# Optimization experiments

Hardware: AMD Instinct MI355X
Metric: run time of the kernel (lower is better)

Reference implementation:

```python
import jax, jax.numpy as jnp
from jax import lax
import numpy as np

D_MODEL = 1024
BATCH = 16
SEQ = 2048
DEPTH = 4

GRID_W = 64
CTX_LEN = 256

MLA_HEADS = 8
MLA_Q_LORA = 384
MLA_KV_LORA = 256
MLA_NOPE = 64
MLA_ROPE = 32
MLA_V = 64
MLA_WIDTH = MLA_HEADS * MLA_V
ROPE_BASE = 10000.0
Q_BLOCK = 128

CONV_WIDTH = 512
CONV_K = 3

RW_HEADS = 8
RW_HEAD = 64
RW_WIDTH = RW_HEADS * RW_HEAD
RW_DECAY_LORA = 64
RW_ICLR_LORA = 64
RW_GATE_LORA = 128
RW_GN_EPS = 64e-5
RW_IN = 3 * RW_WIDTH + 2 * RW_DECAY_LORA + 2 * RW_ICLR_LORA + RW_GATE_LORA

N_BRANCH = 3
IN_SPLITS = (MLA_Q_LORA, MLA_KV_LORA, MLA_ROPE, CONV_WIDTH, CONV_WIDTH, CONV_WIDTH, RW_IN, N_BRANCH * D_MODEL)
D_IN = MLA_Q_LORA + MLA_KV_LORA + MLA_ROPE + 3 * CONV_WIDTH + RW_IN + N_BRANCH * D_MODEL

D_FF = -(-(8 * D_MODEL) // (3 * 256)) * 256

LN_EPS = 1e-5
RMS_EPS = 1e-6


F32 = jnp.float32


def _split(x, sizes):
    offs = np.cumsum(sizes)[:-1].tolist()
    return jnp.split(x, offs, axis=-1)


def layer_norm(x, g, b):
    xf = x.astype(F32)
    mu = jnp.mean(xf, -1, keepdims=True)
    var = jnp.mean(jnp.square(xf - mu), -1, keepdims=True)
    return ((xf - mu) * lax.rsqrt(var + LN_EPS) * g + b).astype(x.dtype)


def rms_norm(x, g):
    xf = x.astype(F32)
    return (xf * lax.rsqrt(jnp.mean(jnp.square(xf), -1, keepdims=True) + RMS_EPS) * g).astype(x.dtype)


def modulate(x, shift, scale):
    return x * (1.0 + scale) + shift


def axial_rope_angles(seq_len):
    rows = seq_len // GRID_W
    row = jnp.repeat(jnp.arange(rows), GRID_W).astype(F32)
    col = jnp.tile(jnp.arange(GRID_W), rows).astype(F32)
    axis_dim = MLA_ROPE // 2
    inv = ROPE_BASE ** (-jnp.arange(0, axis_dim, 2, dtype=F32) / axis_dim)
    return row[:, None] * inv, col[:, None] * inv


def _rot(x, ang):
    x1, x2 = jnp.split(x, 2, axis=-1)
    cos, sin = jnp.cos(ang).astype(x.dtype), jnp.sin(ang).astype(x.dtype)
    return jnp.concatenate([x1 * cos - x2 * sin, x1 * sin + x2 * cos], axis=-1)


def axial_rope(x, ang_row, ang_col):
    extra = (1,) * (x.ndim - 3)
    ar = ang_row.reshape(ang_row.shape[0], *extra, ang_row.shape[-1])
    ac = ang_col.reshape(ang_col.shape[0], *extra, ang_col.shape[-1])
    xr, xc = jnp.split(x, 2, axis=-1)
    return jnp.concatenate([_rot(xr, ar), _rot(xc, ac)], axis=-1)


def mla_project(cq, ckv, krope, q_norm, w_uq, kv_norm, w_ukv, angles):
    B, T, _ = cq.shape
    q = (rms_norm(cq, q_norm) @ w_uq).reshape(B, T, MLA_HEADS, MLA_NOPE + MLA_ROPE)
    kv = (rms_norm(ckv, kv_norm) @ w_ukv).reshape(B, T, MLA_HEADS, MLA_NOPE + MLA_V)
    q_nope, q_rope = q[..., :MLA_NOPE], q[..., MLA_NOPE:]
    k_nope, v = kv[..., :MLA_NOPE], kv[..., MLA_NOPE:]
    if angles is not None:
        q_rope = axial_rope(q_rope, *angles)
        krope = axial_rope(krope, *angles)
    k_rope = jnp.broadcast_to(krope[:, :, None, :], (B, T, MLA_HEADS, MLA_ROPE))
    return (jnp.concatenate([q_nope, q_rope], -1), jnp.concatenate([k_nope, k_rope], -1), v)


def attention(q, k, v):
    s = jnp.einsum('bqhd,bkhd->bhqk', q, k, preferred_element_type=F32) * (MLA_NOPE + MLA_ROPE) ** -0.5
    p = jax.nn.softmax(s, axis=-1).astype(v.dtype)
    return jnp.einsum('bhqk,bkhd->bqhd', p, v)


def blocked_attention(q, k, v):
    B, T, H, D = q.shape
    nb = T // Q_BLOCK
    qb = q.reshape(B, nb, Q_BLOCK, H, D).swapaxes(0, 1)
    ob = lax.map(lambda qi: attention(qi, k, v), qb)
    return ob.swapaxes(0, 1).reshape(B, T, H * v.shape[-1])


def _pad_seq(u):
    return jnp.pad(u, ((0, 0), (1, 1), (0, 0)))


def short_conv(h, gate_b, gate_c, w):
    up = _pad_seq(gate_c * h)
    return gate_b * (up[:, :-2] * w[0] + up[:, 1:-1] * w[1] + up[:, 2:] * w[2])


def _heads(t):
    return t.reshape(*t.shape[:-1], RW_HEADS, RW_HEAD)


def rwkv_features(part, mu, w0, w_up, a0, a_up, g_up, k_k, k_a):
    B, T, _ = part.shape
    up = _pad_seq(part)
    part = part + (0.5 * (up[:, :-2] + up[:, 2:]) - part) * mu
    r, k, v, wd, ad, gd = _split(part, (RW_WIDTH, RW_WIDTH, RW_WIDTH, 2 * RW_DECAY_LORA, 2 * RW_ICLR_LORA, RW_GATE_LORA))
    wd = wd.reshape(B, T, 2, RW_DECAY_LORA)
    ad = ad.reshape(B, T, 2, RW_ICLR_LORA)
    w_log = -jax.nn.softplus(-(w0 + jnp.einsum('btzl,zlc->btzc', jnp.tanh(wd), w_up))) - 0.5
    decay = jnp.exp(-jnp.exp(w_log.astype(F32)))
    a = jax.nn.sigmoid(a0 + jnp.einsum('btzl,zlc->btzc', ad, a_up))
    g = jax.nn.sigmoid(gd) @ g_up
    kkf = _heads(k * k_k).astype(F32)
    kk = kkf * lax.rsqrt(jnp.maximum(jnp.sum(jnp.square(kkf), -1, keepdims=True), 1e-24))
    k_dir = k[:, :, None, :] * (1.0 + (a - 1.0) * k_a)
    return (r, k, v, g, kk, decay, a, k_dir)


def wkv_scan(state, r, w, k, v, kk, a, reverse):
    xs = tuple(jnp.moveaxis(t.astype(F32), 1, 0) for t in (r, w, k, v, kk, a))

    def step(S, inp):
        r_t, w_t, k_t, v_t, kk_t, a_t = inp
        s_kk = jnp.einsum('bhvk,bhk->bhv', S, kk_t)
        S = S * w_t[:, :, None, :] - s_kk[..., None] * (kk_t * a_t)[:, :, None, :] + v_t[..., None] * k_t[:, :, None, :]
        return S, jnp.einsum('bhvk,bhk->bhv', S, r_t)

    S, ys = lax.scan(step, state, xs, reverse=reverse)
    return S, jnp.moveaxis(ys, 0, 1)


def wkv_direction(state, feats, z, reverse):
    r, k, v, g, kk, decay, a, k_dir = feats
    return wkv_scan(state, _heads(r), _heads(decay[:, :, z]), _heads(k_dir[:, :, z]), _heads(v), kk,
                    _heads(a[:, :, z]), reverse)


def rwkv_readout(y, feats, r_k, gn_g, gn_b):
    r, k, v, g = feats[:4]
    B, T = r.shape[:2]
    mu = jnp.mean(y, -1, keepdims=True)
    var = jnp.mean(jnp.square(y - mu), -1, keepdims=True)
    yn = ((y - mu) * lax.rsqrt(var + RW_GN_EPS)).reshape(B, T, RW_WIDTH) * gn_g + gn_b
    bonus = jnp.sum(_heads(r * k * r_k).astype(F32), -1, keepdims=True) * _heads(v).astype(F32)
    return ((yn + bonus.reshape(B, T, RW_WIDTH)) * g).astype(r.dtype)


def gated_merge(gate_logits, br_a, br_b, br_c):
    gates = jax.nn.sigmoid(gate_logits).reshape(*gate_logits.shape[:-1], N_BRANCH, D_MODEL)
    return gates[..., 0, :] * br_a + gates[..., 1, :] * br_b + gates[..., 2, :] * br_c


def swiglu(h, w13, w2):
    u, gt = jnp.split(h @ w13, 2, axis=-1)
    return (jax.nn.silu(u) * gt) @ w2


def setup_inputs(seed: int = 0) -> dict:
    key = jax.random.key(seed)
    ks = iter(jax.random.split(key, 40))
    L, D = DEPTH, D_MODEL
    beta = (8.0 * DEPTH) ** -0.25

    def nrm(shape, scale):
        return jax.random.normal(next(ks), shape, F32) * scale

    return {
        "x": nrm((BATCH, SEQ, D), 1.0),
        "c": nrm((BATCH, D), 1.0),
        "ctx": nrm((BATCH, CTX_LEN, D), 1.0),
        "c_ctx": nrm((D,), 1.0),
        "mod_w": nrm((L, D, 6 * D), 0.5 * D ** -0.5),
        "mod_b": nrm((L, 6 * D), 0.02),
        "w_in": nrm((L, D, D_IN), D ** -0.5),
        "q_norm": 1.0 + nrm((L, MLA_Q_LORA), 0.02),
        "w_uq": nrm((L, MLA_Q_LORA, MLA_HEADS * (MLA_NOPE + MLA_ROPE)), MLA_Q_LORA ** -0.5),
        "kv_norm": 1.0 + nrm((L, MLA_KV_LORA), 0.02),
        "w_ukv": nrm((L, MLA_KV_LORA, MLA_HEADS * (MLA_NOPE + MLA_V)), MLA_KV_LORA ** -0.5),
        "w_o_attn": nrm((L, MLA_WIDTH, D), MLA_WIDTH ** -0.5),
        "conv_w": nrm((L, CONV_K, CONV_WIDTH), CONV_K ** -0.5),
        "w_o_conv": nrm((L, CONV_WIDTH, D), CONV_WIDTH ** -0.5),
        "rw_mu": jax.random.uniform(next(ks), (L, RW_IN), F32),
        "rw_w0": jax.random.uniform(next(ks), (L, 2, RW_WIDTH), F32, -6.0, 1.0),
        "rw_w_up": nrm((L, 2, RW_DECAY_LORA, RW_WIDTH), 0.1),
        "rw_a0": nrm((L, 2, RW_WIDTH), 0.5),
        "rw_a_up": nrm((L, 2, RW_ICLR_LORA, RW_WIDTH), RW_ICLR_LORA ** -0.5),
        "rw_g_up": nrm((L, RW_GATE_LORA, RW_WIDTH), RW_GATE_LORA ** -0.5),
        "rw_k_k": 0.85 + nrm((L, RW_WIDTH), 0.02),
        "rw_k_a": 1.0 + nrm((L, RW_WIDTH), 0.02),
        "rw_r_k": nrm((L, RW_WIDTH), 0.1),
        "rw_gn_g": 1.0 + nrm((L, RW_WIDTH), 0.02),
        "rw_gn_b": nrm((L, RW_WIDTH), 0.02),
        "w_o_rwkv": nrm((L, RW_WIDTH, D), RW_WIDTH ** -0.5),
        "w_out": nrm((L, D, D), beta * D ** -0.5),
        "ln1_g": 1.0 + nrm((L, D), 0.02),
        "ln1_b": nrm((L, D), 0.02),
        "ffn_w13": nrm((L, D, 2 * D_FF), D ** -0.5),
        "ffn_w2": nrm((L, D_FF, D), beta * D_FF ** -0.5),
        "ln2_g": 1.0 + nrm((L, D), 0.02),
        "ln2_b": nrm((L, D), 0.02),
    }


def reference(x, c, ctx, c_ctx, mod_w, mod_b, w_in, q_norm, w_uq, kv_norm, w_ukv, w_o_attn,
              conv_w, w_o_conv, rw_mu, rw_w0, rw_w_up, rw_a0, rw_a_up, rw_g_up, rw_k_k, rw_k_a,
              rw_r_k, rw_gn_g, rw_gn_b, w_o_rwkv, w_out, ln1_g, ln1_b, ffn_w13, ffn_w2, ln2_g, ln2_b):
    B, T, _ = x.shape
    angles = axial_rope_angles(T)
    alpha = (2.0 * DEPTH) ** 0.25
    s_lat = jax.nn.silu(c)
    s_ctx = jax.nn.silu(c_ctx)
    xc = ctx
    for l in range(DEPTH):
        last = l == DEPTH - 1
        sh1, sc1, g1, sh2, sc2, g2 = jnp.split((s_lat @ mod_w[l] + mod_b[l])[:, None, :], 6, axis=-1)
        csh1, csc1, cg1, csh2, csc2, cg2 = jnp.split(s_ctx @ mod_w[l] + mod_b[l], 6, axis=-1)

        cq_l, ckv_l, kr_l, ch_l, cb_l, cc_l, rw_l, gt_l = _split(modulate(x, sh1, sc1) @ w_in[l], IN_SPLITS)
        cq_c, ckv_c, kr_c, ch_c, cb_c, cc_c, rw_c, gt_c = _split(modulate(xc, csh1, csc1) @ w_in[l], IN_SPLITS)

        q_l, k_l, v_l = mla_project(cq_l, ckv_l, kr_l, q_norm[l], w_uq[l], kv_norm[l], w_ukv[l], angles)
        q_c, k_c, v_c = mla_project(cq_c, ckv_c, kr_c, q_norm[l], w_uq[l], kv_norm[l], w_ukv[l], None)
        att_l = blocked_attention(q_l, jnp.concatenate([k_c, k_l], 1), jnp.concatenate([v_c, v_l], 1))

        rw_par = (rw_mu[l], rw_w0[l], rw_w_up[l], rw_a0[l], rw_a_up[l], rw_g_up[l], rw_k_k[l], rw_k_a[l])
        feats_c = rwkv_features(rw_c, *rw_par)
        feats_l = rwkv_features(rw_l, *rw_par)
        zero_state = jnp.zeros((B, RW_HEADS, RW_HEAD, RW_HEAD), F32)
        sf_c, yf_c = wkv_direction(zero_state, feats_c, 0, False)
        sb_c, yb_c = wkv_direction(zero_state, feats_c, 1, True)
        _, yf_l = wkv_direction(sf_c, feats_l, 0, False)
        _, yb_l = wkv_direction(sb_c, feats_l, 1, True)
# ... rest of the reference not shown
```

## Files before the change

kernel.hip:

```cpp
#include <hip/hip_runtime.h>
#include <hip/hip_cooperative_groups.h>
#include <cstdio>
#include <cstdint>
namespace cg = cooperative_groups;

typedef unsigned short bf16_t;
typedef short bf16x8 __attribute__((ext_vector_type(8)));
typedef float f32x4 __attribute__((ext_vector_type(4)));

#ifndef PROBE_MASK
#define PROBE_MASK 0
#endif
constexpr int BATCH = 16, SEQ = 2048, CTXL = 256, DM = 1024, DEPTH = 4, DFF = 2816, DIN = 7200;
constexpr int TPB = SEQ + CTXL;
constexpr int MROWS = BATCH * TPB;
constexpr int NTHREADS = 512;
constexpr int LDS_BYTES = 152 * 1024;
constexpr float ALPHA = 1.681792830507429f;
constexpr float QSCALE = 0.10206207261596575f * 1.4426950408889634f;

constexpr size_t WO_IN = 0;
constexpr size_t WO_UQ = WO_IN + (size_t)7296 * 1024;
constexpr size_t WO_UKV = WO_UQ + (size_t)768 * 384;
constexpr size_t WO_OA = WO_UKV + (size_t)1024 * 256;
// ... 723 lines not shown
    unpack8(r.c, cv); unpack8(r.a, av); unpack8(r.b, bv);
    const f32x4 m0 = *(const f32x4*)m, m1 = *(const f32x4*)(m + 4);
#pragma unroll
    for (int i = 0; i < 8; ++i) o[i] = cv[i] + (0.5f * (av[i] + bv[i]) - cv[i]) * (i < 4 ? m0[i] : m1[i - 4]);
}
template <int N0>
__device__ __forceinline__ void scan_produce_elem(const float* pl, int fq, const Raw3x2 (&rr)[2], const Raw3x2 (&rk)[2], const Raw3x2 (&rv)[2],
                                                  const f32x4 (&aw)[2], const f32x4 (&aa)[2], float& ss, float* frow) {
#pragma unroll
    for (int nn = 0; nn < 2; ++nn) {
        const int n = N0 + nn;
        const int c4 = n * 16 + fq * 4;
        float r4[4], k4[4], v4[4];
        sh4(rr[nn], *(const f32x4*)(pl + 0 * 64 + c4), r4);
        sh4(rk[nn], *(const f32x4*)(pl + 1 * 64 + c4), k4);
        sh4(rv[nn], *(const f32x4*)(pl + 2 * 64 + c4), v4);
        const f32x4 w0 = *(const f32x4*)(pl + 3 * 64 + c4);
        const f32x4 a0 = *(const f32x4*)(pl + 4 * 64 + c4);
        const f32x4 kkp = *(const f32x4*)(pl + 5 * 64 + c4);
        const f32x4 kap = *(const f32x4*)(pl + 6 * 64 + c4);
        f32x4 dw, kd, kf4, a4;
#pragma unroll
        for (int j = 0; j < 4; ++j) {
            const float x = -(aw[nn][j] + w0[j]);
            const float sp = fmaxf(x, 0.f) + __logf(1.0f + __expf(-fabsf(x)));
            const float wl = -sp - 0.5f;
            dw[j] = __expf(-__expf(wl));
            const float a = __builtin_amdgcn_rcpf(1.0f + __expf(-(aa[nn][j] + a0[j])));
            a4[j] = a;
            const float kf = k4[j] * kkp[j];
            kf4[j] = kf; ss += kf * kf;
            kd[j] = k4[j] * (1.0f + (a - 1.0f) * kap[j]);
        }
        *(f32x4*)(frow + 0 * 64 + c4) = kf4;
        *(f32x4*)(frow + 1 * 64 + c4) = dw;
        *(f32x4*)(frow + 2 * 64 + c4) = a4;
        *(f32x4*)(frow + 3 * 64 + c4) = kd;
        *(f32x4*)(frow + 4 * 64 + c4) = (f32x4){r4[0], r4[1], r4[2], r4[3]};
        *(f32x4*)(frow + 5 * 64 + c4) = (f32x4){v4[0], v4[1], v4[2], v4[3]};
    }
}
__device__ __forceinline__ void scan_produce_A(const Params& p, const float* pl, int b, int h, int z, int s0, float* frow0, int lane, ProdState& st) {
    const int fr = lane & 15, fq = lane >> 4;
    const int pp = scan_pos(z, s0 + fr);
    const bool hp = (pp != 0 && pp != CTXL), hn = (pp != CTXL - 1 && pp != TPB - 1);
    const bf16_t* hr = (const bf16_t*)(p.ws + OFF_R3) + ((size_t)b * TPB + pp) * 1920;
    const bf16_t* W = (const bf16_t*)(p.ws + OFF_W);
    Raw3x4 qw[2], qa[2];
    const bf16_t* pc = hr + z * 64 + fq * 8; const bf16_t* pa = hp ? pc - 1920 : pc; const bf16_t* pb = hn ? pc + 1920 : pc;
#pragma unroll
    for (int ks = 0; ks < 2; ++ks) { qw[ks] = ld3x4(pc, pa, pb, hp, hn, 1536 + ks * 32); qa[ks] = ld3x4(pc, pa, pb, hp, hn, 1664 + ks * 32); }
    f32x4 accw[4], acca[4];
#pragma unroll
    for (int n = 0; n < 4; ++n) { accw[n] = (f32x4){0.f, 0.f, 0.f, 0.f}; acca[n] = (f32x4){0.f, 0.f, 0.f, 0.f}; }
#pragma unroll
    for (int ks = 0; ks < 2; ++ks) {
        bf16x8 bw[4], ba[4];
#pragma unroll
        for (int n = 0; n < 4; ++n) {
            const size_t wo = ((size_t)z * 512 + h * 64 + n * 16 + fr) * 64 + ks * 32 + fq * 8;
            bw[n] = *(const bf16x8*)(W + WO_UP + wo); ba[n] = *(const bf16x8*)(W + WO_AUP + wo);
        }
        float t8[8];
        sh8(qw[ks], pl + 7 * 64 + ks * 32 + fq * 8, t8);
#pragma unroll
        for (int i = 0; i < 8; ++i) { const float e = __expf(2.0f * t8[i]); t8[i] = 1.0f - 2.0f * __builtin_amdgcn_rcpf(e + 1.0f); }
        const bf16x8 aw = pack8(t8);
        sh8(qa[ks], pl + 8 * 64 + ks * 32 + fq * 8, t8);
        const bf16x8 aa = pack8(t8);
#pragma unroll
        for (int n = 0; n < 4; ++n) {
            accw[n] = __builtin_amdgcn_mfma_f32_16x16x32_bf16(bw[n], aw, accw[n], 0, 0, 0);
            acca[n] = __builtin_amdgcn_mfma_f32_16x16x32_bf16(ba[n], aa, acca[n], 0, 0, 0);
        }
    }
#pragma unroll
    for (int n = 0; n < 4; ++n) { st.aw[n] = accw[n]; st.aa[n] = acca[n]; }
}
__device__ __forceinline__ void scan_produce_B(const Params& p, const float* pl, int b, int h, int z, int s0, float* frow0, int lane, const ProdState& st) {
    const int fr = lane & 15, fq = lane >> 4;
    const int pp = scan_pos(z, s0 + fr);
    const bool hp = (pp != 0 && pp != CTXL), hn = (pp != CTXL - 1 && pp != TPB - 1);
    const bf16_t* hr = (const bf16_t*)(p.ws + OFF_R3) + ((size_t)b * TPB + pp) * 1920;
    Raw3x2 rr0[2], rk0[2], rv0[2], rr1[2], rk1[2], rv1[2];
    const bf16_t* pc = hr + h * 64 + fq * 4; const bf16_t* pa = hp ? pc - 1920 : pc; const bf16_t* pb = hn ? pc + 1920 : pc;
#pragma unroll
    for (int nn = 0; nn < 2; ++nn) {
        const int C4 = nn * 16, C5 = C4 + 32;
        rr0[nn] = ld3x2(pc, pa, pb, hp, hn, C4); rk0[nn] = ld3x2(pc, pa, pb, hp, hn, 512 + C4); rv0[nn] = ld3x2(pc, pa, pb, hp, hn, 1024 + C4);
        rr1[nn] = ld3x2(pc, pa, pb, hp, hn, C5); rk1[nn] = ld3x2(pc, pa, pb, hp, hn, 512 + C5); rv1[nn] = ld3x2(pc, pa, pb, hp, hn, 1024 + C5);
    }
    float ss = 0.f;
    float* frow = frow0 + fr * FSTR;
    const f32x4 w01[2] = {st.aw[0], st.aw[1]}, a01[2] = {st.aa[0], st.aa[1]}, w23[2] = {st.aw[2], st.aw[3]}, a23[2] = {st.aa[2], st.aa[3]};
    scan_produce_elem<0>(pl, fq, rr0, rk0, rv0, w01, a01, ss, frow);
    scan_produce_elem<2>(pl, fq, rr1, rk1, rv1, w23, a23, ss, frow);
    ss = fqsum(ss);
    const float inv = rsqrtf(fmaxf(ss, 1e-24f));
#pragma unroll
    for (int n = 0; n < 4; ++n) {
        const int c4 = n * 16 + fq * 4;
        f32x4 kk = *(const f32x4*)(frow + 0 * 64 + c4);
        f32x4 bb = *(const f32x4*)(frow + 2 * 64 + c4);
#pragma unroll
        for (int j = 0; j < 4; ++j) { kk[j] = kk[j] * inv; bb[j] = kk[j] * bb[j]; }
        *(f32x4*)(frow + 0 * 64 + c4) = kk;
        *(f32x4*)(frow + 2 * 64 + c4) = bb;
    }
}

typedef float f32x2 __attribute__((ext_vector_type(2)));
struct ScanHead { f32x4 kk[2]; f32x2 v; };
struct ScanBody { f32x4 w[2], bb[2], kd[2], r[2]; };
__device__ __forceinline__ void scan_ldh(ScanHead& c, const float* f, const float* fv) {
#pragma unroll
    for (int q = 0; q < 2; ++q) c.kk[q] = *(const f32x4*)(f + 0 * 64 + 4 * q);
    c.v = *(const f32x2*)fv;
}
__device__ __forceinline__ void scan_ldb(ScanBody& c, const float* f) {
#pragma unroll
    for (int q = 0; q < 2; ++q) {
        c.w[q] = *(const f32x4*)(f + 1 * 64 + 4 * q); c.bb[q] = *(const f32x4*)(f + 2 * 64 + 4 * q);
        c.kd[q] = *(const f32x4*)(f + 3 * 64 + 4 * q); c.r[q] = *(const f32x4*)(f + 4 * 64 + 4 * q);
    }
}
__device__ __forceinline__ void scan_unit(const Params& p, int l, int u, unsigned char* lds) {
    const int tid = ltid(), wid = __builtin_amdgcn_readfirstlane(tid >> 6), lane = tid & 63;
    const int b = u >> 4, h = (u >> 1) & 7, z = u & 1;
    float* fb = (float*)lds;
    bf16_t* Y = (bf16_t*)(p.ws + (z == 0 ? OFF_YF : OFF_YB));
    float* pl = fb + 3 * CHUNK * FSTR;
    for (int i = tid; i < 9 * 64; i += NTHREADS) {
        const int a = i >> 6, c = i & 63, C = h * 64 + c;
        float v;
        if (a < 3) v = p.rw_mu[(size_t)l * 1920 + a * 512 + C];
        else if (a == 3) v = p.rw_w0[((size_t)l * 2 + z) * 512 + C];
        else if (a == 4) v = p.rw_a0[((size_t)l * 2 + z) * 512 + C];
        else if (a == 5) v = p.rw_k_k[(size_t)l * 512 + C];
        else if (a == 6) v = p.rw_k_a[(size_t)l * 512 + C];
        else if (a == 7) v = p.rw_mu[(size_t)l * 1920 + 1536 + z * 64 + c];
        else v = p.rw_mu[(size_t)l * 1920 + 1664 + z * 64 + c];
        pl[i] = v;
    }
    __syncthreads();
    if (wid < 4) {
        f32x2 S2[8];
#pragma unroll
        for (int j = 0; j < 8; ++j) S2[j] = (f32x2){0.f, 0.f};
        __syncthreads();
        for (int c = 0; c < NCHUNK; ++c) {
            const float* fbc = fb + (c % 3) * CHUNK * FSTR + 8 * (lane & 7);
            const float* fbv = fb + (c % 3) * CHUNK * FSTR + 320 + 16 * wid + 2 * (lane >> 3);
            bf16_t* yp = Y + ((size_t)b * TPB) * 512 + h * 64 + 16 * wid + 2 * (lane >> 3);
            ScanHead ha, hb; ScanBody ba, bb_;
            scan_ldh(ha, fbc, fbv); scan_ldb(ba, fbc);
#define SCAN_STEP(HC, BC, HN, BN, SL) { \
                if ((SL) + 1 < CHUNK) { scan_ldh(HN, fbc + ((SL) + 1) * FSTR, fbv + ((SL) + 1) * FSTR); scan_ldb(BN, fbc + ((SL) + 1) * FSTR); } \
                f32x2 d0 = (f32x2){0.f, 0.f}, d1 = (f32x2){0.f, 0.f}; \
                _Pragma("unroll") for (int q = 0; q < 4; ++q) { const f32x2 k2 = (f32x2){HC.kk[q >> 1][2 * (q & 1)], HC.kk[q >> 1][2 * (q & 1) + 1]}; \
                    d0 = __builtin_elementwise_fma(S2[q], k2, d0); d1 = __builtin_elementwise_fma(S2[4 + q], k2, d1); } \
                const float sk0 = red8(d0[0] + d0[1]), sk1 = red8(d1[0] + d1[1]); \
                const f32x2 n0 = (f32x2){-sk0, -sk0}, n1 = (f32x2){-sk1, -sk1}, v0 = (f32x2){HC.v[0], HC.v[0]}, v1 = (f32x2){HC.v[1], HC.v[1]}; \
                f32x2 y0 = (f32x2){0.f, 0.f}, y1 = (f32x2){0.f, 0.f}; \
                _Pragma("unroll") for (int q = 0; q < 4; ++q) { \
                    const f32x2 w2 = (f32x2){BC.w[q >> 1][2 * (q & 1)], BC.w[q >> 1][2 * (q & 1) + 1]}, b2 = (f32x2){BC.bb[q >> 1][2 * (q & 1)], BC.bb[q >> 1][2 * (q & 1) + 1]}; \
                    const f32x2 kd2 = (f32x2){BC.kd[q >> 1][2 * (q & 1)], BC.kd[q >> 1][2 * (q & 1) + 1]}, r2 = (f32x2){BC.r[q >> 1][2 * (q & 1)], BC.r[q >> 1][2 * (q & 1) + 1]}; \
                    f32x2 t0 = S2[q] * w2; t0 = __builtin_elementwise_fma(b2, n0, t0); t0 = __builtin_elementwise_fma(kd2, v0, t0); \
                    f32x2 t1 = S2[4 + q] * w2; t1 = __builtin_elementwise_fma(b2, n1, t1); t1 = __builtin_elementwise_fma(kd2, v1, t1); \
                    S2[q] = t0; S2[4 + q] = t1; \
                    y0 = __builtin_elementwise_fma(t0, r2, y0); y1 = __builtin_elementwise_fma(t1, r2, y1); } \
                const float ya = red8(y0[0] + y0[1]), yb = red8(y1[0] + y1[1]); \
                const int pp = scan_pos(z, c * CHUNK + (SL)); \
                if ((lane & 7) == 0) *(unsigned*)(yp + (size_t)pp * 512) = pk_bf16(ya, yb); }
#pragma unroll 1
            for (int sl = 0; sl < CHUNK; sl += 2) {
                SCAN_STEP(ha, ba, hb, bb_, sl)
                SCAN_STEP(hb, bb_, ha, ba, sl + 1)
            }
            __syncthreads();
        }
    } else {
        ProdState st;
#pragma unroll
        for (int n = 0; n < 4; ++n) { st.aw[n] = (f32x4){0.f, 0.f, 0.f, 0.f}; st.aa[n] = (f32x4){0.f, 0.f, 0.f, 0.f}; }
        const int nrep = launder_i(1 + ((PROBE_MASK >> 10) & 1));
        const int pair = (wid - 4) >> 1, ph = (wid - 4) & 1;
        {
            float* f0 = fb + (pair % 3) * CHUNK * FSTR + ph * 16 * FSTR;
            scan_produce_A(p, pl, b, h, z, pair * CHUNK + ph * 16, f0, lane, st);
            if (pair == 0) scan_produce_B(p, pl, b, h, z, ph * 16, f0, lane, st);
        }
        __syncthreads();
        for (int c = 0; c < NCHUNK; ++c) {
            for (int rr_ = 0; rr_ < nrep; ++rr_) {
            if (pair == ((c + 1) & 1)) {
                if (c + 1 < NCHUNK) scan_produce_B(p, pl, b, h, z, (c + 1) * CHUNK + ph * 16, fb + ((c + 1) % 3) * CHUNK * FSTR + ph * 16 * FSTR, lane, st);
            } else {
                if (c + 2 < NCHUNK) scan_produce_A(p, pl, b, h, z, (c + 2) * CHUNK + ph * 16, fb + ((c + 2) % 3) * CHUNK * FSTR + ph * 16 * FSTR, lane, st);
            }
            }
            __syncthreads();
        }
    }
}

constexpr int ATT_STAGE = 20480;
__device__ __forceinline__ void attn_unit(const Params& p, int b, int h, int q0, int nkeys, unsigned char* lds, int do_write) {
    const int tid = ltid(), wid = __builtin_amdgcn_readfirstlane(tid >> 6), lane = tid & 63, fr = lane & 15, fq = lane >> 4;
    bf16_t* Q = (bf16_t*)(p.ws + OFF_Q);
    const bf16_t* KN = (const bf16_t*)(p.ws + OFF_KN);
    const bf16_t* KR = (const bf16_t*)(p.ws + OFF_KR);
    const bf16_t* VT = (const bf16_t*)(p.ws + OFF_VT);
    const size_t rb = (size_t)b * TPB;
    bf16x8 qf[2][3];
#pragma unroll
    for (int nq = 0; nq < 2; ++nq)
#pragma unroll
        for (int ks = 0; ks < 3; ++ks) qf[nq][ks] = *(const bf16x8*)(Q + (rb + q0 + wid * 32 + nq * 16 + fr) * 768 + h * 96 + ks * 32 + fq * 8);
    f32x4 oacc[4][2];
#pragma unroll
    for (int mt = 0; mt < 4; ++mt)
#pragma unroll
        for (int nq = 0; nq < 2; ++nq) oacc[mt][nq] = (f32x4){0.f, 0.f, 0.f, 0.f};
    float mrun[2] = {-1e30f, -1e30f}, lsum[2] = {0.f, 0.f};
    const int c8 = (lane & 7) ^ ((4 * wid + (lane >> 4)) & 7);
    const bf16_t* knp = KN + (rb + 8 * wid + (lane >> 3)) * 512 + h * 64 + c8 * 8;
    const bf16_t* vtp = VT + ((size_t)(b * 8 + h) * 64 + 8 * wid + (lane >> 3)) * TPB + c8 * 8;
    const int c4 = (lane & 3) ^ ((lane >> 4) & 3);
    const bf16_t* krp = KR + (rb + 16 * (wid & 3) + (lane >> 2)) * 32 + c4 * 8;
    auto issue = [&](int t, int stg) {
        unsigned char* base = lds + stg * ATT_STAGE;
        const int k0 = t * 64;
        __builtin_amdgcn_global_load_lds((const GLB_AS unsigned*)(knp + (size_t)k0 * 512), (LDS_AS unsigned*)(base + wid * 1024), 16, 0, 0);
        __builtin_amdgcn_global_load_lds((const GLB_AS unsigned*)(vtp + k0), (LDS_AS unsigned*)(base + 12288 + wid * 1024), 16, 0, 0);
        if (wid < 4) __builtin_amdgcn_global_load_lds((const GLB_AS unsigned*)(krp + (size_t)k0 * 32), (LDS_AS unsigned*)(base + 8192 + wid * 1024), 16, 0, 0);
    };
    const int ntile = nkeys / 64;
    const int kz = fr >> 1, rz = (fr >> 2) & 3;
    issue(0, 0);
    asm volatile("s_waitcnt vmcnt(0)" ::: "memory");
    __builtin_amdgcn_s_barrier();
    asm volatile("" ::: "memory");
    for (int t = 0; t < ntile; ++t) {
        if (t + 1 < ntile) issue(t + 1, (t + 1) & 1);
        const unsigned char* Ks = lds + (t & 1) * ATT_STAGE;
        const unsigned char* Rs = Ks + 8192;
        const unsigned char* Vs = Ks + 12288;
        f32x4 sacc[4][2];
#pragma unroll
        for (int km = 0; km < 4; ++km)
#pragma unroll
            for (int nq = 0; nq < 2; ++nq) sacc[km][nq] = (f32x4){0.f, 0.f, 0.f, 0.f};
#pragma unroll
        for (int ks = 0; ks < 3; ++ks)
#pragma unroll
            for (int km = 0; km < 4; ++km) {
                const bf16x8 kf = ks < 2 ? *(const bf16x8*)(Ks + (km * 16 + fr) * 128 + (((ks * 4 + fq) ^ kz) * 16))
                                         : *(const bf16x8*)(Rs + (km * 16 + fr) * 64 + ((fq ^ rz) * 16));
#pragma unroll
                for (int nq = 0; nq < 2; ++nq) sacc[km][nq] = __builtin_amdgcn_mfma_f32_16x16x32_bf16(kf, qf[nq][ks], sacc[km][nq], 0, 0, 0);
            }
        bf16x8 pf[2][2];
#pragma unroll
        for (int nq = 0; nq < 2; ++nq) {
            float mx = -1e30f;
#pragma unroll
            for (int km = 0; km < 4; ++km)
#pragma unroll
                for (int j = 0; j < 4; ++j) mx = fmaxf(mx, sacc[km][nq][j]);
            mx = fqmax(mx);
            const float mnew = fmaxf(mrun[nq], mx);
            const float alpha = __builtin_amdgcn_exp2f(mrun[nq] - mnew);
            mrun[nq] = mnew;
            float ps = 0.f;
#pragma unroll
            for (int km = 0; km < 4; ++km)
#pragma unroll
                for (int j = 0; j < 4; ++j) { const float e = __builtin_amdgcn_exp2f(sacc[km][nq][j] - mnew); sacc[km][nq][j] = e; ps += e; }
            lsum[nq] = lsum[nq] * alpha + ps;
#pragma unroll
            for (int mt = 0; mt < 4; ++mt) oacc[mt][nq] = oacc[mt][nq] * alpha;
#pragma unroll
            for (int kc = 0; kc < 2; ++kc) {
                union { uint4 u; bf16x8 v; } r;
                r.u.x = pk_bf16(sacc[2 * kc][nq][0], sacc[2 * kc][nq][1]); r.u.y = pk_bf16(sacc[2 * kc][nq][2], sacc[2 * kc][nq][3]);
                r.u.z = pk_bf16(sacc[2 * kc + 1][nq][0], sacc[2 * kc + 1][nq][1]); r.u.w = pk_bf16(sacc[2 * kc + 1][nq][2], sacc[2 * kc + 1][nq][3]);
                pf[kc][nq] = r.v;
            }
        }
#pragma unroll
        for (int mt = 0; mt < 4; ++mt)
#pragma unroll
            for (int kc = 0; kc < 2; ++kc) {
                union { uint2 h2[2]; bf16x8 v; } r;
                const unsigned char* vrow = Vs + (mt * 16 + fr) * 128 + (fq & 1) * 8;
                r.h2[0] = *(const uint2*)(vrow + (((4 * kc + (fq >> 1)) ^ kz) * 16));
                r.h2[1] = *(const uint2*)(vrow + (((4 * kc + 2 + (fq >> 1)) ^ kz) * 16));
#pragma unroll
                for (int nq = 0; nq < 2; ++nq) oacc[mt][nq] = __builtin_amdgcn_mfma_f32_16x16x32_bf16(r.v, pf[kc][nq], oacc[mt][nq], 0, 0, 0);
            }
        asm volatile("s_waitcnt vmcnt(0) lgkmcnt(0)" ::: "memory");
        __builtin_amdgcn_s_barrier();
        asm volatile("" ::: "memory");
    }
#pragma unroll
    for (int nq = 0; nq < 2; ++nq) {
        const float inv = 1.0f / fqsum(lsum[nq]);
        bf16_t* orow = Q + (rb + q0 + wid * 32 + nq * 16 + fr) * 768 + h * 96;
#pragma unroll
        for (int mt = 0; mt < 4; ++mt) {
            uint2 o; o.x = pk_bf16(oacc[mt][nq][0] * inv, oacc[mt][nq][1] * inv); o.y = pk_bf16(oacc[mt][nq][2] * inv, oacc[mt][nq][3] * inv);
            if (do_write) *(uint2*)(orow + mt * 16 + fq * 4) = o;
        }
    }
}

__device__ __forceinline__ void p3_phase(const Params& pin, int l, unsigned char* lds) {
    const Params p = launder(pin); l = launder_i(l);
    for (int r = 0, nr = launder_i(1 + ((PROBE_MASK >> 1) & 1)); r < nr; ++r)
        for (int u = blockIdx.x; u < 256; u += gridDim.x) scan_unit(p, l, u, lds);
    const int nunits = (l == DEPTH - 1) ? 1024 : 1152;
    for (int r = launder_i(((PROBE_MASK >> 9) & 1) ? 0 : 1); r < 2; ++r)
    for (int u = blockIdx.x; u < nunits; u += gridDim.x) {
        if (u < 1024) { const int bh = u >> 3, qt = u & 7; attn_unit(p, bh >> 3, bh & 7, CTXL + qt * 256, TPB, lds, r); }
        else { const int bh = u - 1024; attn_unit(p, bh >> 3, bh & 7, 0, CTXL, lds, r); }
    }
}

__device__ __forceinline__ void p35_phase(const Params& pin, int l, bool skip_ctx, unsigned char* lds) {
    const Params p = launder(pin); l = launder_i(l); const int tid = ltid();
    const bf16_t* SG = (const bf16_t*)(p.ws + OFF_SG);
    const bf16_t* W = (const bf16_t*)(p.ws + OFF_W) + WO_GUP;
    const bf16_t* YF = (const bf16_t*)(p.ws + OFF_YF);
    const bf16_t* YB = (const bf16_t*)(p.ws + OFF_YB);
    const bf16_t* Hr = (const bf16_t*)(p.ws + OFF_R3);
    bf16_t* RWO = (bf16_t*)(p.ws + OFF_RWO);
    const float* mu = p.rw_mu + (size_t)l * 1920;
    const int lane = tid & 63, wid = tid >> 6, wr = wid >> 1, wc = wid & 1, fr = lane & 15, fq = lane >> 4;
    float* gt = (float*)lds;
    constexpr int GP = 132;
    for (int t = blockIdx.x; t < 288 * 4; t += gridDim.x) {
        int mt, nt; tile_mn(t, 4, mt, nt);
        if (skip_ctx && (mt % 18) < 2) continue;
        f32x4 acc[2][4]; zero_acc<2>(acc);
        gemm_mainloop<2, 1>(acc, SG + (size_t)mt * 128 * 128, 128, 64, W + (size_t)nt * 128 * 128, 128, 2, lds, tid);
#pragma unroll
        for (int m = 0; m < 2; ++m)
#pragma unroll
            for (int n = 0; n < 4; ++n) *(f32x4*)(gt + (wr * 32 + m * 16 + fr) * GP + wc * 64 + n * 16 + fq * 4) = acc[m][n];
        __syncthreads();
        const int pp0 = (mt % 18) * 128;
#pragma unroll 1
        for (int it = 0; it < 4; ++it) {
            const int item = tid + it * NTHREADS, lrow = item >> 4, cg = item & 15, pp = pp0 + lrow;
            const size_t row = (size_t)mt * 128 + lrow;
            const int C = nt * 128 + cg * 8;
            const bool hp = (pp != 0 && pp != CTXL), hn = (pp != CTXL - 1 && pp != TPB - 1);
            const bf16_t* hr = Hr + row * 1920;
            float yf[8], yb[8], r8[8], k8[8], v8[8];
            unpack8(*(const uint4*)(YF + row * 512 + C), yf); unpack8(*(const uint4*)(YB + row * 512 + C), yb);
            shift8(hr, hp, hn, C, mu, r8); shift8(hr, hp, hn, 512 + C, mu, k8); shift8(hr, hp, hn, 1024 + C, mu, v8);
            const float* rkp = p.rw_r_k + (size_t)l * 512 + C;
            float s1 = 0.f, bs = 0.f;
#pragma unroll
            for (int i = 0; i < 8; ++i) { yf[i] += yb[i]; s1 += yf[i]; bs += r8[i] * k8[i] * rkp[i]; }
            s1 = red8(s1); bs = red8(bs);
            const float mean = s1 * (1.0f / 64.0f);
            float s2 = 0.f;
#pragma unroll
            for (int i = 0; i < 8; ++i) { const float d = yf[i] - mean; s2 += d * d; }
            s2 = red8(s2);
            const float rstd = rsqrtf(s2 * (1.0f / 64.0f) + 64e-5f);
            const float* ggp = p.rw_gn_g + (size_t)l * 512 + C; const float* gbp = p.rw_gn_b + (size_t)l * 512 + C;
            const f32x4 g0 = *(const f32x4*)(gt + lrow * GP + cg * 8), g1 = *(const f32x4*)(gt + lrow * GP + cg * 8 + 4);
            float o[8];
#pragma unroll
            for (int i = 0; i < 8; ++i) o[i] = ((yf[i] - mean) * rstd * ggp[i] + gbp[i] + bs * v8[i]) * (i < 4 ? g0[i] : g1[i - 4]);
            uint4 ov; ov.x = pk_bf16(o[0], o[1]); ov.y = pk_bf16(o[2], o[3]); ov.z = pk_bf16(o[4], o[5]); ov.w = pk_bf16(o[6], o[7]);
            *(uint4*)(RWO + row * 512 + C) = ov;
        }
        __syncthreads();
    }
}

__device__ __forceinline__ void p4_phase(const Params& pin, bool skip_ctx, unsigned char* lds) {
    const Params p = launder(pin); const int tid = ltid();
    const bf16_t* XM = (const bf16_t*)(p.ws + OFF_R6);
    const bf16_t* W = (const bf16_t*)(p.ws + OFF_W);
    bf16_t* MG = (bf16_t*)(p.ws + OFF_MRG);
    const int lane = tid & 63, wid = tid >> 6, wr = wid >> 1, wc = wid & 1, fr = lane & 15, fq = lane >> 4;
    auto seg = [&](int t, int j) {
        int mt, nt; tile_mn(t, 8, mt, nt);
        const int i = j >> 1; Seg g;
        if (!(j & 1)) { g.A = XM + (size_t)mt * 128 * 1024; g.lda = 1024; g.a_kstep = 64; g.Bt = W + WO_IN + (size_t)(4224 + i * 1024 + nt * 128) * 1024; g.ldb = 1024; g.nk = 16; }
        else {
            if (i == 0) { g.A = (const bf16_t*)(p.ws + OFF_Q) + (size_t)mt * 128 * 768; g.lda = 768; g.a_kstep = 96; g.Bt = W + WO_OA; }
            else if (i == 1) { g.A = (const bf16_t*)(p.ws + OFF_R5) + (size_t)mt * 128 * 512; g.lda = 512; g.a_kstep = 64; g.Bt = W + WO_OC; }
            else { g.A = (const bf16_t*)(p.ws + OFF_RWO) + (size_t)mt * 128 * 512; g.lda = 512; g.a_kstep = 64; g.Bt = W + WO_OR; }
            g.Bt += (size_t)nt * 128 * 512; g.ldb = 512; g.nk = 8;
        }
        return g;
    };
    auto valid = [&](int t) { int mt, nt; tile_mn(t, 8, mt, nt); return !(skip_ctx && (mt % 18) < 2); };
    auto nextv = [&](int t) { while (t < 288 * 8 && !valid(t)) t += gridDim.x; return t; };
    int st = 0; bool first = true;
    for (int t = nextv(blockIdx.x); t < 288 * 8;) {
        int mt, nt; tile_mn(t, 8, mt, nt);
        const int tn = nextv(t + gridDim.x); const bool hn = tn < 288 * 8;
        f32x4 mg[2][4]; zero_acc<2>(mg);
        for (int i = 0; i < 3; ++i) {
            f32x4 g[2][4]; zero_acc<2>(g);
            gemm_stream<2, 1>(g, seg(t, 2 * i), seg(t, 2 * i + 1), true, first, st, lds, tid); first = false;
            f32x4 a[2][4]; zero_acc<2>(a);
            const bool lastseg = (i == 2);
            gemm_stream<2, 1>(a, seg(t, 2 * i + 1), lastseg ? seg(hn ? tn : t, 0) : seg(t, 2 * i + 2), lastseg ? hn : true, false, st, lds, tid);
#pragma unroll
            for (int m = 0; m < 2; ++m)
#pragma unroll
                for (int n = 0; n < 4; ++n)
#pragma unroll
                    for (int j = 0; j < 4; ++j) mg[m][n][j] += sigmoidf_(g[m][n][j]) * a[m][n][j];
        }
#pragma unroll
        for (int m = 0; m < 2; ++m) {
            const size_t row = (size_t)mt * 128 + wr * 32 + m * 16 + fr;
#pragma unroll
            for (int n = 0; n < 4; ++n) {
                uint2 o; o.x = pk_bf16(mg[m][n][0], mg[m][n][1]); o.y = pk_bf16(mg[m][n][2], mg[m][n][3]);
                *(uint2*)(MG + row * 1024 + nt * 128 + wc * 64 + n * 16 + fq * 4) = o;
            }
        }
        t = tn;
    }
}

__device__ __forceinline__ void resid_gemm_phase(const Params& pin, int l, size_t a_off, int lda, int nk, size_t w_off, int ldb, int goff, bool x_from_input, const float* lng, const float* lnb, bool skip_ctx, unsigned char* lds) {
    const Params p = launder(pin); l = launder_i(l);
    const int tid = ltid();
    const int lane = tid & 63, wid = tid >> 6, wr = wid >> 1, wc = wid & 1, fr = lane & 15, fq = lane >> 4;
    const bf16_t* A = (const bf16_t*)(p.ws + a_off);
    const bf16_t* Wt = (const bf16_t*)(p.ws + OFF_W) + w_off;
    for (int t = blockIdx.x; t < 144 * 8; t += gridDim.x) {
        int mt, nt; tile_mn(t, 8, mt, nt);
        if (skip_ctx && (mt % 9) == 0) continue;
        f32x4 acc[4][4]; zero_acc<4>(acc);
        gemm_mainloop<4, 1>(acc, A + (size_t)mt * 256 * lda, lda, 64, Wt + (size_t)nt * 128 * ldb, ldb, nk, lds, tid);
        const int b = mt / 9, pp0 = (mt % 9) * 256;
        const float* gv = modv_ptr(p, l, b, pp0) + goff;
        const float* stats = (const float*)(p.ws + OFF_STATS);
#pragma unroll
        for (int m = 0; m < 4; ++m) {
            const int pp = pp0 + wr * 64 + m * 16 + fr;
            const float* xi = x_rd(p, x_from_input, b, pp);
            float* xo = x_wr(p, b, pp);
            float mean = 0.f, rstd = 1.f;
            if (!x_from_input) { const size_t row = (size_t)mt * 256 + wr * 64 + m * 16 + fr; mean = stats[row * 2]; rstd = stats[row * 2 + 1]; }
#pragma unroll
            for (int n = 0; n < 4; ++n) {
                const int col = nt * 128 + wc * 64 + n * 16 + fq * 4;
                f32x4 xv = *(const f32x4*)(xi + col); const f32x4 g4 = *(const f32x4*)(gv + col);
                if (!x_from_input) {
                    const f32x4 lg = *(const f32x4*)(lng + col), lb = *(const f32x4*)(lnb + col);
#pragma unroll
                    for (int j = 0; j < 4; ++j) xv[j] = (xv[j] - mean) * rstd * lg[j] + lb[j];
                }
                f32x4 o;
#pragma unroll
                for (int j = 0; j < 4; ++j) o[j] = ALPHA * xv[j] + g4[j] * acc[m][n][j];
                *(f32x4*)(xo + col) = o;
            }
        }
    }
}

__device__ __forceinline__ void ln_phase(const Params& pin, const float* g, const float* bta, int lmod, int shoff, bool write_xmod, bool write_x, bool skip_ctx) {
    const Params p = launder(pin); lmod = launder_i(lmod);
    const int tid = ltid(), wid = tid >> 6, lane = tid & 63;
    bf16_t* xm = (bf16_t*)(p.ws + OFF_R6);
    float* stats = (float*)(p.ws + OFF_STATS);
    for (int row = blockIdx.x * 8 + wid; row < MROWS; row += gridDim.x * 8) {
        const int b = row / TPB, pp = row % TPB;
        if (skip_ctx && pp < CTXL) continue;
        float* xp = x_wr(p, b, pp);
        f32x4 v[4];
        float s = 0.f;
#pragma unroll
        for (int i = 0; i < 4; ++i) { v[i] = *(const f32x4*)(xp + i * 256 + lane * 4); s += (v[i][0] + v[i][1]) + (v[i][2] + v[i][3]); }
        const float mean = wave_sum(s) * (1.0f / 1024.0f);
        float q = 0.f;
#pragma unroll
        for (int i = 0; i < 4; ++i)
#pragma unroll
            for (int j = 0; j < 4; ++j) { const float d = v[i][j] - mean; q += d * d; }
        const float rstd = rsqrtf(wave_sum(q) * (1.0f / 1024.0f) + 1e-5f);
        if (lane == 0) { stats[(size_t)row * 2] = mean; stats[(size_t)row * 2 + 1] = rstd; }
        const float* mv = write_xmod ? modv_ptr(p, lmod, b, pp) + shoff : nullptr;
#pragma unroll
        for (int i = 0; i < 4; ++i) {
            const int c = i * 256 + lane * 4;
            const f32x4 g4 = *(const f32x4*)(g + c), b4 = *(const f32x4*)(bta + c);
            f32x4 o;
#pragma unroll
            for (int j = 0; j < 4; ++j) o[j] = (v[i][j] - mean) * rstd * g4[j] + b4[j];
            if (write_x) *(f32x4*)(xp + c) = o;
            if (write_xmod) {
                const f32x4 sh = *(const f32x4*)(mv + c), sc = *(const f32x4*)(mv + 1024 + c);
                uint2 ov; ov.x = pk_bf16(o[0] * (1.f + sc[0]) + sh[0], o[1] * (1.f + sc[1]) + sh[1]); ov.y = pk_bf16(o[2] * (1.f + sc[2]) + sh[2], o[3] * (1.f + sc[3]) + sh[3]);
                *(uint2*)(xm + (size_t)row * 1024 + c) = ov;
            }
        }
    }
}

__device__ __forceinline__ void p7_phase(const Params& pin, bool skip_ctx, unsigned char* lds) {
    const Params p = launder(pin); const int tid = ltid();
    const bf16_t* A = (const bf16_t*)(p.ws + OFF_R6);
    const bf16_t* W = (const bf16_t*)(p.ws + OFF_W) + WO_13;
    bf16_t* HF = (bf16_t*)(p.ws + OFF_HF);
    const int lane = tid & 63, wid = tid >> 6, wr = wid >> 2, wc = wid & 3, fr = lane & 15, fq = lane >> 4;
    auto seg = [&](int t) { int mt, nt; tile_mn(t, 22, mt, nt); Seg g; g.A = A + (size_t)mt * 256 * 1024; g.Bt = W + (size_t)nt * 256 * 1024; g.lda = 1024; g.a_kstep = 64; g.ldb = 1024; g.nk = 16; return g; };
    auto valid = [&](int t) { int mt, nt; tile_mn(t, 22, mt, nt); return !(skip_ctx && (mt % 9) == 0); };
    auto nextv = [&](int t) { while (t < 144 * 22 && !valid(t)) t += gridDim.x; return t; };
    int st = 0; bool first = true;
    for (int t = nextv(blockIdx.x); t < 144 * 22;) {
        int mt, nt; tile_mn(t, 22, mt, nt);
        const int tn = nextv(t + gridDim.x); const bool hn = tn < 144 * 22;
        f32x4 acc[8][4]; zero_acc<8>(acc);
        gemm_stream256(acc, seg(t), seg(hn ? tn : t), hn, first, st, lds, tid); first = false;
        const int G = nt * 4 + wc;
#pragma unroll
        for (int m = 0; m < 8; ++m) {
            const size_t row = (size_t)mt * 256 + wr * 128 + m * 16 + fr;
#pragma unroll
            for (int n = 0; n < 2; ++n) {
                float o[4];
#pragma unroll
                for (int j = 0; j < 4; ++j) o[j] = siluf_(acc[m][n][j]) * acc[m][n + 2][j];
                uint2 ov; ov.x = pk_bf16(o[0], o[1]); ov.y = pk_bf16(o[2], o[3]);
                *(uint2*)(HF + row * DFF + G * 32 + n * 16 + fq * 4) = ov;
            }
        }
        t = tn;
    }
}

__global__ void __launch_bounds__(NTHREADS) fwd_megakernel(Params p) {
    extern __shared__ __attribute__((aligned(16))) unsigned char lds[];
    cg::grid_group grid = cg::this_grid();
    unsigned* gbar = (unsigned*)(p.ws + OFF_BAR); unsigned epoch = 0;
#define GSYNC() grid_barrier(gbar, epoch)
    if (p.ws == nullptr) grid.sync();
    modv_phase(p, lds);
    convert_layer(p, 0, lds);
    {
        bf16_t* Wm = (bf16_t*)(p.ws + OFF_W) + WO_IN + (size_t)672 * 1024;
        for (int i = blockIdx.x * NTHREADS + threadIdx.x; i < 96 * 1024 / 2; i += gridDim.x * NTHREADS) ((unsigned*)Wm)[i] = 0u;
    }
    GSYNC();
    xmod0_phase(p);
    GSYNC();
#pragma unroll 1
    for (int l = 0; l < DEPTH; ++l) {
        const bool last = (l == DEPTH - 1);
        for (int r = 0, nr = launder_i(1 + ((PROBE_MASK >> 2) & 1)); r < nr; ++r) p1_phase(p, lds);
        GSYNC();
        for (int r = 0, nr = launder_i(1 + ((PROBE_MASK >> 3) & 1)); r < nr; ++r) p2a_phase(p, l);
        GSYNC();
        for (int r = 0, nr = launder_i(1 + ((PROBE_MASK >> 4) & 1)); r < nr; ++r) p2b_phase(p, l, lds);
        GSYNC();
        p3_phase(p, l, lds);
        GSYNC();
        for (int r = 0, nr = launder_i(1 + ((PROBE_MASK >> 5) & 1)); r < nr; ++r) p35_phase(p, l, last, lds);
        GSYNC();
        for (int r = 0, nr = launder_i(1 + ((PROBE_MASK >> 6) & 1)); r < nr; ++r) p4_phase(p, last, lds);
        GSYNC();
        resid_gemm_phase(p, l, OFF_MRG, 1024, 16, WO_OUT, 1024, 2048, l == 0, p.ln2_g + (l > 0 ? l - 1 : 0) * 1024, p.ln2_b + (l > 0 ? l - 1 : 0) * 1024, last, lds);
        GSYNC();
        ln_phase(p, p.ln1_g + l * 1024, p.ln1_b + l * 1024, l, 3072, true, false, last);
        GSYNC();
        for (int r = 0, nr = launder_i(1 + ((PROBE_MASK >> 0) & 1)); r < nr; ++r) p7_phase(p, last, lds);
        GSYNC();
        resid_gemm_phase(p, l, OFF_HF, DFF, 44, WO_2, DFF, 5120, false, p.ln1_g + l * 1024, p.ln1_b + l * 1024, last, lds);
        GSYNC();
        ln_phase(p, p.ln2_g + l * 1024, p.ln2_b + l * 1024, last ? l : l + 1, 0, !last, last, last);
        if (!last) for (int r = 0, nr = launder_i(1 + ((PROBE_MASK >> 7) & 1)); r < nr; ++r) convert_layer(p, l + 1, lds);
        for (int r = 0, nr = launder_i(((PROBE_MASK >> 8) & 1) * 10); r < nr; ++r) GSYNC();
        GSYNC();
    }
}

extern "C" void kernel_launch(void* const* d_in, const int* in_sizes, int n_in, void* d_out,
                              int out_size, void* d_ws, size_t ws_size, hipStream_t stream) {
    static int grid_blocks = 0;
    if (!grid_blocks) {
        int dev = 0, cus = 0, per_cu = 0;
        hipGetDevice(&dev);
        hipDeviceGetAttribute(&cus, hipDeviceAttributeMultiprocessorCount, dev);
        if (hipFuncSetAttribute((const void*)fwd_megakernel, hipFuncAttributeMaxDynamicSharedMemorySize, LDS_BYTES) != hipSuccess)
            fprintf(stderr, "hipFuncSetAttribute failed\n");
        hipOccupancyMaxActiveBlocksPerMultiprocessor(&per_cu, (const void*)fwd_megakernel, NTHREADS, LDS_BYTES);
        if (per_cu < 1) fprintf(stderr, "occupancy query says %d blocks/CU\n", per_cu);
        (void)hipGetLastError();
        grid_blocks = cus > 0 ? cus : 256;
        if (ws_size < WS_END) { fprintf(stderr, "workspace too small: %zu < %zu\n", ws_size, (size_t)WS_END); grid_blocks = -1; }
        if (n_in != 33) { fprintf(stderr, "expected 33 inputs, got %d\n", n_in); grid_blocks = -1; }
    }
    if (grid_blocks < 0) return;
    if (hipMemsetAsync((unsigned char*)d_ws + OFF_BAR, 0, 1024, stream) != hipSuccess) fprintf(stderr, "memset failed\n");
    Params p{};
    const float** pp = (const float**)&p;
    for (int i = 0; i < 33; ++i) pp[i] = (const float*)d_in[i];
    p.out = (float*)d_out;
    p.ws = (unsigned char*)d_ws;
    void* args[] = {&p};
    hipError_t e = hipLaunchCooperativeKernel((void*)fwd_megakernel, dim3(grid_blocks), dim3(NTHREADS), args, LDS_BYTES, stream);
    if (e != hipSuccess) fprintf(stderr, "cooperative launch failed: %s (grid %d)\n", hipGetErrorString(e), grid_blocks);
}
```

Measured before the change: 13.00 ms.

## Split residual GEMM tail tiles into half-height tiles and reload scan body per step

With a 256-block grid, the residual GEMM phase (144*8 = 1152 tiles) now processes 1024 full 256-row tiles in four even rounds. The remaining 128 tiles are each split into two 128-row halves, so all 256 blocks share the tail round instead of half the grid idling. Separately, the RWKV scan loop stops double-buffering the per-step body operands: each step loads them just in time and prefetches only the head operands. This is meant to cut register pressure, at the risk of exposing LDS latency.

After: 12.91 ms. Within noise of the previous version (-0.7%).

```diff
diff --git a/kernel.hip b/kernel.hip
--- a/kernel.hip
+++ b/kernel.hip
@@ -899,10 +899,11 @@
             const float* fbc = fb + (c % 3) * CHUNK * FSTR + 8 * (lane & 7);
             const float* fbv = fb + (c % 3) * CHUNK * FSTR + 320 + 16 * wid + 2 * (lane >> 3);
             bf16_t* yp = Y + ((size_t)b * TPB) * 512 + h * 64 + 16 * wid + 2 * (lane >> 3);
-            ScanHead ha, hb; ScanBody ba, bb_;
-            scan_ldh(ha, fbc, fbv); scan_ldb(ba, fbc);
-#define SCAN_STEP(HC, BC, HN, BN, SL) { \
-                if ((SL) + 1 < CHUNK) { scan_ldh(HN, fbc + ((SL) + 1) * FSTR, fbv + ((SL) + 1) * FSTR); scan_ldb(BN, fbc + ((SL) + 1) * FSTR); } \
+            ScanHead ha, hb;
+            scan_ldh(ha, fbc, fbv);
+#define SCAN_STEP(HC, HN, SL) { \
+                ScanBody bd; scan_ldb(bd, fbc + (SL) * FSTR); \
+                if ((SL) + 1 < CHUNK) scan_ldh(HN, fbc + ((SL) + 1) * FSTR, fbv + ((SL) + 1) * FSTR); \
                 f32x2 d0 = (f32x2){0.f, 0.f}, d1 = (f32x2){0.f, 0.f}; \
                 _Pragma("unroll") for (int q = 0; q < 4; ++q) { const f32x2 k2 = (f32x2){HC.kk[q >> 1][2 * (q & 1)], HC.kk[q >> 1][2 * (q & 1) + 1]}; \
                     d0 = __builtin_elementwise_fma(S2[q], k2, d0); d1 = __builtin_elementwise_fma(S2[4 + q], k2, d1); } \
@@ -910,8 +911,8 @@
                 const f32x2 n0 = (f32x2){-sk0, -sk0}, n1 = (f32x2){-sk1, -sk1}, v0 = (f32x2){HC.v[0], HC.v[0]}, v1 = (f32x2){HC.v[1], HC.v[1]}; \
                 f32x2 y0 = (f32x2){0.f, 0.f}, y1 = (f32x2){0.f, 0.f}; \
                 _Pragma("unroll") for (int q = 0; q < 4; ++q) { \
-                    const f32x2 w2 = (f32x2){BC.w[q >> 1][2 * (q & 1)], BC.w[q >> 1][2 * (q & 1) + 1]}, b2 = (f32x2){BC.bb[q >> 1][2 * (q & 1)], BC.bb[q >> 1][2 * (q & 1) + 1]}; \
-                    const f32x2 kd2 = (f32x2){BC.kd[q >> 1][2 * (q & 1)], BC.kd[q >> 1][2 * (q & 1) + 1]}, r2 = (f32x2){BC.r[q >> 1][2 * (q & 1)], BC.r[q >> 1][2 * (q & 1) + 1]}; \
+                    const f32x2 w2 = (f32x2){bd.w[q >> 1][2 * (q & 1)], bd.w[q >> 1][2 * (q & 1) + 1]}, b2 = (f32x2){bd.bb[q >> 1][2 * (q & 1)], bd.bb[q >> 1][2 * (q & 1) + 1]}; \
+                    const f32x2 kd2 = (f32x2){bd.kd[q >> 1][2 * (q & 1)], bd.kd[q >> 1][2 * (q & 1) + 1]}, r2 = (f32x2){bd.r[q >> 1][2 * (q & 1)], bd.r[q >> 1][2 * (q & 1) + 1]}; \
                     f32x2 t0 = S2[q] * w2; t0 = __builtin_elementwise_fma(b2, n0, t0); t0 = __builtin_elementwise_fma(kd2, v0, t0); \
                     f32x2 t1 = S2[4 + q] * w2; t1 = __builtin_elementwise_fma(b2, n1, t1); t1 = __builtin_elementwise_fma(kd2, v1, t1); \
                     S2[q] = t0; S2[4 + q] = t1; \
@@ -921,8 +922,8 @@
                 if ((lane & 7) == 0) *(unsigned*)(yp + (size_t)pp * 512) = pk_bf16(ya, yb); }
 #pragma unroll 1
             for (int sl = 0; sl < CHUNK; sl += 2) {
-                SCAN_STEP(ha, ba, hb, bb_, sl)
-                SCAN_STEP(hb, bb_, ha, ba, sl + 1)
+                SCAN_STEP(ha, hb, sl)
+                SCAN_STEP(hb, ha, sl + 1)
             }
             __syncthreads();
         }
@@ -1181,42 +1182,52 @@
     }
 }
 
+template <int MT>
+__device__ __forceinline__ void resid_tile(const Params& p, int l, const bf16_t* A, int lda, int nk, const bf16_t* Wt, int ldb, int goff, bool x_from_input,
+                                           const float* lng, const float* lnb, int row0, int nt, unsigned char* lds, int tid) {
+    const int lane = tid & 63, wid = tid >> 6, wr = wid >> 1, wc = wid & 1, fr = lane & 15, fq = lane >> 4;
+    f32x4 acc[MT][4]; zero_acc<MT>(acc);
+    gemm_mainloop<MT, 1>(acc, A + (size_t)row0 * lda, lda, 64, Wt + (size_t)nt * 128 * ldb, ldb, nk, lds, tid);
+    const int b = row0 / TPB, pp0 = row0 % TPB;
+    const float* gv = modv_ptr(p, l, b, pp0) + goff;
+    const float* stats = (const float*)(p.ws + OFF_STATS);
+#pragma unroll
+    for (int m = 0; m < MT; ++m) {
+        const int lr = wr * 16 * MT + m * 16 + fr, pp = pp0 + lr;
+        const float* xi = x_rd(p, x_from_input, b, pp);
+        float* xo = x_wr(p, b, pp);
+        float mean = 0.f, rstd = 1.f;
+        if (!x_from_input) { const size_t row = (size_t)row0 + lr; mean = stats[row * 2]; rstd = stats[row * 2 + 1]; }
+#pragma unroll
+        for (int n = 0; n < 4; ++n) {
+            const int col = nt * 128 + wc * 64 + n * 16 + fq * 4;
+            f32x4 xv = *(const f32x4*)(xi + col); const f32x4 g4 = *(const f32x4*)(gv + col);
+            if (!x_from_input) {
+                const f32x4 lg = *(const f32x4*)(lng + col), lb = *(const f32x4*)(lnb + col);
+#pragma unroll
+                for (int j = 0; j < 4; ++j) xv[j] = (xv[j] - mean) * rstd * lg[j] + lb[j];
+            }
+            f32x4 o;
+#pragma unroll
+            for (int j = 0; j < 4; ++j) o[j] = ALPHA * xv[j] + g4[j] * acc[m][n][j];
+            *(f32x4*)(xo + col) = o;
+        }
+    }
+}
 __device__ __forceinline__ void resid_gemm_phase(const Params& pin, int l, size_t a_off, int lda, int nk, size_t w_off, int ldb, int goff, bool x_from_input, const float* lng, const float* lnb, bool skip_ctx, unsigned char* lds) {
     const Params p = launder(pin); l = launder_i(l);
     const int tid = ltid();
-    const int lane = tid & 63, wid = tid >> 6, wr = wid >> 1, wc = wid & 1, fr = lane & 15, fq = lane >> 4;
     const bf16_t* A = (const bf16_t*)(p.ws + a_off);
     const bf16_t* Wt = (const bf16_t*)(p.ws + OFF_W) + w_off;
-    for (int t = blockIdx.x; t < 144 * 8; t += gridDim.x) {
+    const int nfull = (gridDim.x == 256) ? 1024 : 144 * 8;
+    for (int t = blockIdx.x; t < nfull; t += gridDim.x) {
         int mt, nt; tile_mn(t, 8, mt, nt);
         if (skip_ctx && (mt % 9) == 0) continue;
-        f32x4 acc[4][4]; zero_acc<4>(acc);
-        gemm_mainloop<4, 1>(acc, A + (size_t)mt * 256 * lda, lda, 64, Wt + (size_t)nt * 128 * ldb, ldb, nk, lds, tid);
-        const int b = mt / 9, pp0 = (mt % 9) * 256;
-        const float* gv = modv_ptr(p, l, b, pp0) + goff;
-        const float* stats = (const float*)(p.ws + OFF_STATS);
-#pragma unroll
-        for (int m = 0; m < 4; ++m) {
-            const int pp = pp0 + wr * 64 + m * 16 + fr;
-            const float* xi = x_rd(p, x_from_input, b, pp);
-            float* xo = x_wr(p, b, pp);
-            float mean = 0.f, rstd = 1.f;
-            if (!x_from_input) { const size_t row = (size_t)mt * 256 + wr * 64 + m * 16 + fr; mean = stats[row * 2]; rstd = stats[row * 2 + 1]; }
-#pragma unroll
-            for (int n = 0; n < 4; ++n) {
-                const int col = nt * 128 + wc * 64 + n * 16 + fq * 4;
-                f32x4 xv = *(const f32x4*)(xi + col); const f32x4 g4 = *(const f32x4*)(gv + col);
-                if (!x_from_input) {
-                    const f32x4 lg = *(const f32x4*)(lng + col), lb = *(const f32x4*)(lnb + col);
-#pragma unroll
-                    for (int j = 0; j < 4; ++j) xv[j] = (xv[j] - mean) * rstd * lg[j] + lb[j];
-                }
-                f32x4 o;
-#pragma unroll
-                for (int j = 0; j < 4; ++j) o[j] = ALPHA * xv[j] + g4[j] * acc[m][n][j];
-                *(f32x4*)(xo + col) = o;
-            }
-        }
+        resid_tile<4>(p, l, A, lda, nk, Wt, ldb, goff, x_from_input, lng, lnb, mt * 256, nt, lds, tid);
+    }
+    if (nfull == 1024) {
+        int mt, nt; tile_mn(1024 + (blockIdx.x >> 1), 8, mt, nt);
+        if (!(skip_ctx && (mt % 9) == 0)) resid_tile<2>(p, l, A, lda, nk, Wt, ldb, goff, x_from_input, lng, lnb, mt * 256 + (blockIdx.x & 1) * 128, nt, lds, tid);
     }
 }
 
```
